# Kernel optimization log

Measured on AMD Instinct MI355X. Metric: run time of the kernel, lower is better.

Reference implementation:

```python
import jax
import jax.numpy as jnp
from jax import lax
import numpy as np

D_MODEL = 4096
BATCH = 2
SEQ = 4096
DEPTH = 2

MEM_LEN = 256
CONV_W = 4
RMS_EPS = 1e-6
W_A = D_MODEL // 2
NB_A = 8
BS_A = W_A // NB_A
LRU_C = 8.0
W_B = D_MODEL // 2
N_B = 64
H_B = W_B // N_B
R_W = 96
R_A = 96
RWKV_GN_EPS = 64e-5
B_SHIFT_W = 3 * W_B + R_W + R_A
W_C = D_MODEL // 2
H_C = 4
DV_C = W_C // H_C
DQK_C = DV_C // 2
QK_W = H_C * DQK_C
CHUNK = 64
MLSTM_GN_EPS = 1e-6
H_X = 4
DH_X = 128
W_X = H_X * DH_X
N_BRANCH = 4
IN_SIZES = (W_A, W_A, B_SHIFT_W, W_B, 2 * QK_W, W_C, W_C, W_C, 2 * H_C, W_X, W_X, N_BRANCH * D_MODEL)
C_IN = sum(IN_SIZES)


F32 = jnp.float32


def rmsnorm(x, g, eps=RMS_EPS):
    xf = x.astype(F32)
    y = xf * lax.rsqrt(jnp.mean(xf * xf, axis=-1, keepdims=True) + eps)
    return (y * g.astype(F32)).astype(x.dtype)


def head_layernorm(y, w, b, eps):
    mu = jnp.mean(y, axis=-1, keepdims=True)
    yc = y - mu
    var = jnp.mean(yc * yc, axis=-1, keepdims=True)
    out = (yc * lax.rsqrt(var + eps)).reshape(y.shape[0], y.shape[1], -1) * w.astype(F32)
    if b is not None:
        out = out + b.astype(F32)
    return out


def causal_dwconv(u, w, b):
    k_w = w.shape[0]
    s = u.shape[1]
    up = jnp.pad(u, ((0, 0), (k_w - 1, 0), (0, 0)))
    return sum(up[:, j:j + s] * w[j] for j in range(k_w)) + b


def token_shift(p, mu):
    prev = jnp.pad(p, ((0, 0), (1, 0), (0, 0)))[:, :-1]
    return p + (prev - p) * mu


def _lin_combine(left, right):
    a1, b1 = left
    a2, b2 = right
    return a1 * a2, a2 * b1 + b2


def rg_lru_branch(u_in, gate, conv_w, conv_b, w_a, b_a, w_x, b_x, lam):
    bsz, s, _ = u_in.shape
    u = causal_dwconv(u_in, conv_w, conv_b)
    ub = u.reshape(bsz, s, NB_A, BS_A)
    r = jax.nn.sigmoid(jnp.einsum('bsnc,ncd->bsnd', ub, w_a).reshape(bsz, s, W_A) + b_a)
    i = jax.nn.sigmoid(jnp.einsum('bsnc,ncd->bsnd', ub, w_x).reshape(bsz, s, W_A) + b_x)
    log_a = (-LRU_C * r.astype(F32) * jax.nn.softplus(-lam.astype(F32)))
    a = jnp.exp(log_a)
    mult = jnp.sqrt(-jnp.expm1(2.0 * log_a))
    bterm = mult * (i * u).astype(F32)
    _, h = lax.associative_scan(_lin_combine, (a, bterm), axis=1)
    return (h * jax.nn.silu(gate.astype(F32))).astype(u_in.dtype)


def rwkv7_branch(p, gate, mu, w0, w_up, a0, a_up, k_k, k_a, r_k, gn_w, gn_b):
    bsz, s, _ = p.shape
    q = token_shift(p, mu)
    r, k, v, wd, ad = jnp.split(q, [W_B, 2 * W_B, 3 * W_B, 3 * W_B + R_W], axis=-1)
    w_log = -jax.nn.softplus(-(w0 + jnp.tanh(wd) @ w_up)) - 0.5
    decay = jnp.exp(-jnp.exp(w_log.astype(F32)))
    a = jax.nn.sigmoid(a0 + ad @ a_up)

    def heads(t):
        return t.astype(F32).reshape(bsz, s, H_B, N_B)

    r, k, v, decay, a = heads(r), heads(k), heads(v), heads(decay), heads(a)
    kk = k * k_k.astype(F32).reshape(H_B, N_B)
    kk = kk / jnp.maximum(jnp.sqrt(jnp.sum(kk * kk, axis=-1, keepdims=True)), 1e-12)
    k = k * (1.0 + (a - 1.0) * k_a.astype(F32).reshape(H_B, N_B))
    kka = kk * a

    def step(state, inp):
        r_t, w_t, k_t, v_t, kk_t, kka_t = inp
        sa = jnp.einsum('bhij,bhj->bhi', state, kk_t)
        state = (state * w_t[:, :, None, :] - sa[..., None] * kka_t[:, :, None, :]
                 + v_t[..., None] * k_t[:, :, None, :])
        return state, jnp.einsum('bhij,bhj->bhi', state, r_t)

    xs = tuple(jnp.moveaxis(t, 1, 0) for t in (r, decay, k, v, kk, kka))
    state0 = jnp.zeros((bsz, H_B, N_B, N_B), F32)
    _, y = lax.scan(step, state0, xs)
    y = head_layernorm(jnp.moveaxis(y, 0, 1), gn_w, gn_b, RWKV_GN_EPS)
    bonus = (jnp.sum(r * k * r_k.astype(F32), axis=-1, keepdims=True) * v).reshape(bsz, s, W_B)
    return ((y + bonus) * jax.nn.silu(gate.astype(F32))).astype(p.dtype)


def mlstm_branch(qk_in, v_in, o_in, gate, if_in, conv_w, conv_b, b_i, b_f, gn_w):
    bsz, s, _ = v_in.shape
    n_chunks = s // CHUNK
    qk = jax.nn.silu(causal_dwconv(qk_in, conv_w, conv_b))
    q, k = jnp.split(qk, 2, axis=-1)
    q = q.reshape(bsz, s, H_C, DQK_C)
    k = k.reshape(bsz, s, H_C, DQK_C) * (DQK_C ** -0.5)
    v = v_in.reshape(bsz, s, H_C, DV_C)
    i_pre, f_pre = jnp.split(if_in, 2, axis=-1)
    log_i = (i_pre + b_i).astype(F32)
    log_f = jax.nn.log_sigmoid((f_pre + b_f).astype(F32))

    def to_chunks(t):
        t = t.astype(F32).reshape(bsz, n_chunks, CHUNK, H_C, *t.shape[3:])
        return jnp.moveaxis(t, (1, 3), (0, 2))

    causal = jnp.tril(jnp.ones((CHUNK, CHUNK), dtype=bool))

    def chunk_step(carry, inp):
        c_st, n_st, m_st = carry
        qc, kc, vc, li, lf = inp
        bcum = jnp.cumsum(lf, axis=-1)
        g_tot = bcum[..., -1]
        dmat = bcum[..., :, None] - bcum[..., None, :] + li[..., None, :]
        dmat = jnp.where(causal, dmat, -jnp.inf)
        inter = bcum + m_st[..., None]
        m_t = jnp.maximum(inter, jnp.max(dmat, axis=-1))
        w_intra = jnp.exp(dmat - m_t[..., None])
        w_inter = jnp.exp(inter - m_t)
        sc = jnp.einsum('bhld,bhsd->bhls', qc, kc) * w_intra
        num = (w_inter[..., None] * jnp.einsum('bhld,bhde->bhle', qc, c_st)
               + jnp.einsum('bhls,bhse->bhle', sc, vc))
        den = w_inter * jnp.einsum('bhld,bhd->bhl', qc, n_st) + jnp.sum(sc, axis=-1)
        h = num / jnp.maximum(jnp.abs(den), jnp.exp(-m_t))[..., None]
        le = g_tot[..., None] - bcum + li
        m_new = jnp.maximum(g_tot + m_st, jnp.max(le, axis=-1))
        keep = jnp.exp(g_tot + m_st - m_new)
        wk = jnp.exp(le - m_new[..., None])
        c_st = keep[..., None, None] * c_st + jnp.einsum('bhs,bhsd,bhse->bhde', wk, kc, vc)
        n_st = keep[..., None] * n_st + jnp.einsum('bhs,bhsd->bhd', wk, kc)
        return (c_st, n_st, m_new), h

    c0 = jnp.zeros((bsz, H_C, DQK_C, DV_C), F32)
    n0 = jnp.zeros((bsz, H_C, DQK_C), F32)
    m0 = jnp.full((bsz, H_C), -jnp.inf, F32)
    _, h = lax.scan(chunk_step, (c0, n0, m0), tuple(to_chunks(t) for t in (q, k, v, log_i, log_f)))
    h = jnp.moveaxis(h, (0, 2), (1, 3)).reshape(bsz, s, H_C, DV_C)
    o = jax.nn.sigmoid(o_in.astype(F32)).reshape(bsz, s, H_C, DV_C)
    hn = head_layernorm(h * o, gn_w, None, MLSTM_GN_EPS)
    return (hn * jax.nn.silu(gate.astype(F32))).astype(v_in.dtype)


def memory_xattn_branch(q_in, gate, mem_n, w_kv):
    bsz, s, _ = q_in.shape
    m_len = mem_n.shape[1]
    k, v = jnp.split(mem_n @ w_kv, 2, axis=-1)
    k = k.reshape(bsz, m_len, H_X, DH_X)
    v = v.reshape(bsz, m_len, H_X, DH_X)
    q = q_in.reshape(bsz, s, H_X, DH_X)
    logits = jnp.einsum('bshd,bmhd->bhsm', q, k).astype(F32) * (DH_X ** -0.5)
    probs = jax.nn.softmax(logits, axis=-1).astype(v.dtype)
    o = jnp.einsum('bhsm,bmhd->bshd', probs, v).reshape(bsz, s, W_X)
    return (o * jax.nn.silu(gate)).astype(q_in.dtype)


def hybrid_layer(x, mem, norm_g, mem_norm_g, w_in,
                 lru_conv_w, lru_conv_b, lru_wa, lru_ba, lru_wx, lru_bx, lru_lambda,
                 rwkv_mu, rwkv_w0, rwkv_w_up, rwkv_a0, rwkv_a_up, rwkv_k_k, rwkv_k_a, rwkv_r_k,
                 rwkv_gn_w, rwkv_gn_b,
                 mlstm_conv_w, mlstm_conv_b, mlstm_b_i, mlstm_b_f, mlstm_gn_w,
                 xattn_w_kv, w_branch_a, w_branch_b, w_branch_c, w_branch_x, w_out):
    bsz, s, d = x.shape
    h = rmsnorm(x, norm_g)
    proj = h @ w_in
    cuts = [int(c) for c in np.cumsum(IN_SIZES)[:-1]]
    (a_x, a_g, b_s, b_g, c_qk, c_v, c_o, c_g, c_if, x_q, x_g,
     gate_logits) = jnp.split(proj, cuts, axis=-1)
    y_a = rg_lru_branch(a_x, a_g, lru_conv_w, lru_conv_b, lru_wa, lru_ba, lru_wx, lru_bx, lru_lambda)
    y_b = rwkv7_branch(b_s, b_g, rwkv_mu, rwkv_w0, rwkv_w_up, rwkv_a0, rwkv_a_up,
                       rwkv_k_k, rwkv_k_a, rwkv_r_k, rwkv_gn_w, rwkv_gn_b)
    y_c = mlstm_branch(c_qk, c_v, c_o, c_g, c_if, mlstm_conv_w, mlstm_conv_b,
                       mlstm_b_i, mlstm_b_f, mlstm_gn_w)
    y_x = memory_xattn_branch(x_q, x_g, rmsnorm(mem, mem_norm_g), xattn_w_kv)
    gates = jax.nn.sigmoid(gate_logits.reshape(bsz, s, N_BRANCH, d))
    merged = (gates[:, :, 0] * (y_a @ w_branch_a) + gates[:, :, 1] * (y_b @ w_branch_b)
              + gates[:, :, 2] * (y_c @ w_branch_c) + gates[:, :, 3] * (y_x @ w_branch_x))
    return x + merged @ w_out


def setup_inputs(seed: int = 0) -> dict:
    key = jax.random.key(seed)
    ks = iter(jax.random.split(key, 40))
    L, D = DEPTH, D_MODEL

    def nrm(shape, scale):
        return scale * jax.random.normal(next(ks), shape, F32)

    def uni(shape, lo, hi):
        return jax.random.uniform(next(ks), shape, F32, lo, hi)

    u_lru = uni((L, W_A), 0.9, 0.999) ** (1.0 / LRU_C)
    lru_lambda = jnp.log(u_lru) - jnp.log1p(-u_lru)
    return {
        'x': nrm((BATCH, SEQ, D), 1.0),
        'mem': nrm((BATCH, MEM_LEN, D), 1.0),
        'norm_g': 1.0 + nrm((L, D), 0.01),
        'mem_norm_g': 1.0 + nrm((L, D), 0.01),
        'w_in': nrm((L, D, C_IN), D ** -0.5),
        'lru_conv_w': nrm((L, CONV_W, W_A), CONV_W ** -0.5),
        'lru_conv_b': nrm((L, W_A), 0.01),
        'lru_wa': nrm((L, NB_A, BS_A, BS_A), BS_A ** -0.5),
        'lru_ba': nrm((L, W_A), 0.01),
        'lru_wx': nrm((L, NB_A, BS_A, BS_A), BS_A ** -0.5),
        'lru_bx': nrm((L, W_A), 0.01),
        'lru_lambda': lru_lambda,
        'rwkv_mu': uni((L, B_SHIFT_W), 0.0, 1.0),
        'rwkv_w0': uni((L, W_B), -6.0, -1.0),
        'rwkv_w_up': nrm((L, R_W, W_B), 0.5 * R_W ** -0.5),
        'rwkv_a0': nrm((L, W_B), 0.1),
        'rwkv_a_up': nrm((L, R_A, W_B), R_A ** -0.5),
        'rwkv_k_k': 0.85 + nrm((L, W_B), 0.05),
        'rwkv_k_a': 1.0 + nrm((L, W_B), 0.05),
        'rwkv_r_k': nrm((L, H_B, N_B), 0.1),
        'rwkv_gn_w': 1.0 + nrm((L, W_B), 0.01),
        'rwkv_gn_b': nrm((L, W_B), 0.01),
        'mlstm_conv_w': nrm((L, CONV_W, 2 * QK_W), CONV_W ** -0.5),
        'mlstm_conv_b': nrm((L, 2 * QK_W), 0.01),
        'mlstm_b_i': nrm((L, H_C), 0.1),
        'mlstm_b_f': uni((L, H_C), 3.0, 6.0),
        'mlstm_gn_w': 1.0 + nrm((L, W_C), 0.01),
        'xattn_w_kv': nrm((L, D, 2 * W_X), D ** -0.5),
        'w_branch_a': nrm((L, W_A, D), W_A ** -0.5),
        'w_branch_b': nrm((L, W_B, D), W_B ** -0.5),
        'w_branch_c': nrm((L, W_C, D), W_C ** -0.5),
        'w_branch_x': nrm((L, W_X, D), W_X ** -0.5),
# ... rest of the reference not shown
```

## Files before the change

kernel.hip:

```cpp
#include <hip/hip_runtime.h>
#include <cstdio>
#include <cstdint>

#ifndef MK_PER_PHASE
#define MK_PER_PHASE 0
#endif

#define LAS __attribute__((address_space(3)))
#define GAS __attribute__((address_space(1)))
typedef unsigned short bf16;
typedef short bf16x8 __attribute__((ext_vector_type(8)));
typedef short s16x4 __attribute__((ext_vector_type(4)));
typedef float f32x4 __attribute__((ext_vector_type(4)));
typedef float f32x2 __attribute__((ext_vector_type(2)));
typedef unsigned u32x4 __attribute__((ext_vector_type(4)));
typedef unsigned u32x2 __attribute__((ext_vector_type(2)));
typedef int i32x4 __attribute__((ext_vector_type(4)));

constexpr int D = 4096, NBATCH = 2, SEQ = 4096, M = NBATCH * SEQ, DEPTH = 2, MEML = 256, MM = NBATCH * MEML;
constexpr int CIN = 38088;
constexpr int NPJ = 38400;
constexpr int PC_AX = 0, PC_AG = 2048, PC_BR = 4096, PC_BK = 6144, PC_BV = 8192, PC_BWD = 10240, PC_BAD = 10368, PC_BG = 10496,
              PC_CQK = 12544, PC_CV = 14592, PC_CG = 16640, PC_XQ = 18688, PC_XG = 19200, PC_IF = 19712, PC_CO = 19968, PC_GATE = 22016;
constexpr int PN_IF = PC_IF / 256;
// ... 351 lines not shown
            for (int m = 0; m < 4; ++m) { const int row = row0 + ai * 128 + m * 16; float d8[8], a8[8];
#pragma unroll
                for (int n = 0; n < 2; ++n)
#pragma unroll
                    for (int j = 0; j < 4; ++j) { const int q = 4 * n + j;
                        const float wl = -softplusf_(-(cw0[q] + acc[ai][0][m][n][j])) - 0.5f; d8[q] = __expf(-__expf(wl)); a8[q] = sigm(ca0[q] + acc[ai][1][m][n][j]); }
                float* pd = WDEC + ((((size_t)((row >> 12) * 32 + (ch0 >> 6)) * SEQ + (row & (SEQ - 1))) * 5 + 1) * 64 + (ch0 & 63)); float* pa = AA + (size_t)row * 2048 + ch0;
                *(f32x4*)pd = (f32x4){d8[0], d8[1], d8[2], d8[3]}; *(f32x4*)(pd + 4) = (f32x4){d8[4], d8[5], d8[6], d8[7]};
                *(f32x4*)pa = (f32x4){a8[0], a8[1], a8[2], a8[3]}; *(f32x4*)(pa + 4) = (f32x4){a8[4], a8[5], a8[6], a8[7]};
            }
    }
};
__device__ __forceinline__ void gl2_issue(u32x4& a0, u32x4& a1, const void* pa, unsigned voff) {
    asm volatile("s_nop 4\n\tglobal_load_dwordx4 %0, %2, %3\n\tglobal_load_dwordx4 %1, %2, %3 offset:256" : "=&v"(a0), "=&v"(a1) : "v"(voff), "s"(pa) : "memory"); }
__device__ __forceinline__ void gl4f_issue(u32x4& a0, u32x4& a1, u32x4& a2, u32x4& a3, const void* pa, unsigned voff) {
    asm volatile("s_nop 4\n\tglobal_load_dwordx4 %0, %4, %5\n\tglobal_load_dwordx4 %1, %4, %5 offset:64\n\tglobal_load_dwordx4 %2, %4, %5 offset:512\n\tglobal_load_dwordx4 %3, %4, %5 offset:576"
                 : "=&v"(a0), "=&v"(a1), "=&v"(a2), "=&v"(a3) : "v"(voff), "s"(pa) : "memory"); }
#define GL_WAIT8(g) asm volatile("s_waitcnt vmcnt(0)" : "+v"(g[0]), "+v"(g[1]), "+v"(g[2]), "+v"(g[3]), "+v"(g[4]), "+v"(g[5]), "+v"(g[6]), "+v"(g[7]) :: "memory")
#define GL_WAIT16(g) asm volatile("s_waitcnt vmcnt(0)" : "+v"(g[0]), "+v"(g[1]), "+v"(g[2]), "+v"(g[3]), "+v"(g[4]), "+v"(g[5]), "+v"(g[6]), "+v"(g[7]), \
                                  "+v"(g[8]), "+v"(g[9]), "+v"(g[10]), "+v"(g[11]), "+v"(g[12]), "+v"(g[13]), "+v"(g[14]), "+v"(g[15]) :: "memory")
struct EpiMerge {
    static constexpr bool PERM = true, HOOK = true;
    const bf16* GL; bf16* O; static constexpr int ldg = NPJ;
    __device__ __forceinline__ void hook(f32x4 (&acc)[2][2][4][2], const pg8::Unit& u, int br, int wr, int wc, int fr, int fq) const {
        const unsigned voff = (unsigned)(fr * (ldg * 2) + (wc * 32 + 8 * fq) * 2);
        const char* base = (const char*)GL + ((size_t)(u.pm * 256 + wr * 64) * ldg + br * 4096 + u.pn * 256) * 2;
#pragma unroll
        for (int ai = 0; ai < 2; ++ai) { u32x4 g[16];
#pragma unroll
            for (int m = 0; m < 4; ++m) { const char* pm_ = base + (size_t)(ai * 128 + m * 16) * (ldg * 2); gl2_issue(g[4 * m], g[4 * m + 1], pm_, voff); gl2_issue(g[4 * m + 2], g[4 * m + 3], pm_ + 8192, voff); }
            GL_WAIT16(g);
#pragma unroll
            for (int m = 0; m < 4; ++m)
#pragma unroll
                for (int bj = 0; bj < 2; ++bj) { float f0[8], f1[8]; unpack8(g[4 * m + bj], f0); unpack8(g[4 * m + 2 + bj], f1);
#pragma unroll
                    for (int n = 0; n < 2; ++n)
#pragma unroll
                        for (int j = 0; j < 4; ++j) { const int q = 4 * n + j; acc[ai][bj][m][n][j] *= (1.0f + __expf(-f1[q])) * __builtin_amdgcn_rcpf(1.0f + __expf(-f0[q])); } } }
    }
    __device__ __forceinline__ void operator()(const f32x4 (&acc)[2][2][4][2], const pg8::Unit& u, int wr, int wc, int fr, int fq) const {
        const int row0 = u.pm * 256 + wr * 64 + fr, col0 = u.pn * 256 + wc * 32 + 8 * fq;
        const unsigned voff = (unsigned)(fr * (ldg * 2) + (wc * 32 + 8 * fq) * 2);
        const char* base = (const char*)GL + ((size_t)(u.pm * 256 + wr * 64) * ldg + 3 * 4096 + u.pn * 256) * 2;
#pragma unroll
        for (int ai = 0; ai < 2; ++ai) { u32x4 g[8];
#pragma unroll
            for (int m = 0; m < 4; ++m) gl2_issue(g[2 * m], g[2 * m + 1], base + (size_t)(ai * 128 + m * 16) * (ldg * 2), voff);
            GL_WAIT8(g);
#pragma unroll
            for (int m = 0; m < 4; ++m) { const int row = row0 + ai * 128 + m * 16;
#pragma unroll
                for (int bj = 0; bj < 2; ++bj) { float f[8]; unpack8(g[2 * m + bj], f);
                    const f32x4 v0 = acc[ai][bj][m][0], v1 = acc[ai][bj][m][1];
                    u32x4 w; w.x = cvt_pk_bf16(v0[0] * sigm(f[0]), v0[1] * sigm(f[1])); w.y = cvt_pk_bf16(v0[2] * sigm(f[2]), v0[3] * sigm(f[3]));
                    w.z = cvt_pk_bf16(v1[0] * sigm(f[4]), v1[1] * sigm(f[5])); w.w = cvt_pk_bf16(v1[2] * sigm(f[6]), v1[3] * sigm(f[7]));
                    *(u32x4*)(O + (size_t)row * 4096 + col0 + bj * 128) = w; } } }
    }
};
struct EpiOut {
    static constexpr bool PERM = false, HOOK = false;
    const float* XI; float* XO;
    __device__ __forceinline__ void operator()(const f32x4 (&acc)[2][2][4][2], const pg8::Unit& u, int wr, int wc, int fr, int fq) const {
        const int row0 = u.pm * 256 + wr * 64 + fr, col0 = u.pn * 256 + wc * 32 + 4 * fq;
        const unsigned voff = (unsigned)(fr * 16384 + (wc * 32 + 4 * fq) * 4);
        const char* base = (const char*)XI + ((size_t)(u.pm * 256 + wr * 64) * 4096 + u.pn * 256) * 4;
#pragma unroll
        for (int ai = 0; ai < 2; ++ai) { u32x4 g[16];
#pragma unroll
            for (int m = 0; m < 4; ++m) gl4f_issue(g[4 * m], g[4 * m + 1], g[4 * m + 2], g[4 * m + 3], base + (size_t)(ai * 128 + m * 16) * 16384, voff);
            GL_WAIT16(g);
#pragma unroll
            for (int m = 0; m < 4; ++m) { const size_t off = (size_t)(row0 + ai * 128 + m * 16) * 4096 + col0;
#pragma unroll
                for (int bj = 0; bj < 2; ++bj)
#pragma unroll
                    for (int n = 0; n < 2; ++n) { const f32x4 xi = __builtin_bit_cast(f32x4, g[4 * m + 2 * bj + n]); *(f32x4*)(XO + off + bj * 128 + n * 16) = xi + acc[ai][bj][m][n]; } } }
    }
};

struct Frame { LAS unsigned char* lds; int tid, lane, wave, bid, nblk; };
__device__ __forceinline__ Frame reframe(const Frame& G) { Frame F; F.lds = G.lds; F.wave = opaque_s(G.wave); F.lane = lane_id(); F.tid = F.wave * 64 + F.lane; F.bid = opaque_s(G.bid); F.nblk = opaque_s(G.nblk); return F; }

__device__ __forceinline__ void tr_item(const float* W, size_t ldw, bf16* WT, size_t ldt, LAS float* scr, int k0, int n0, int lane) {
    float tv[32];
#pragma unroll
    for (int i = 0; i < 32; ++i) tv[i] = W[(size_t)(k0 + 2 * i + (lane >> 5)) * ldw + n0 + (lane & 31)];
#pragma unroll
    for (int i = 0; i < 32; ++i) scr[(2 * i + (lane >> 5)) * 33 + (lane & 31)] = tv[i];
    LDS_WAIT(); asm volatile("" ::: "memory");
    const int c = lane & 7;
#pragma unroll
    for (int j = 0; j < 4; ++j) { const int n = (lane >> 3) + 8 * j; const LAS float* s = scr + (8 * c) * 33 + n;
        u32x4 o; o.x = pk2(s[0 * 33], s[1 * 33]); o.y = pk2(s[2 * 33], s[3 * 33]); o.z = pk2(s[4 * 33], s[5 * 33]); o.w = pk2(s[6 * 33], s[7 * 33]);
        *(u32x4*)(WT + (size_t)(n0 + n) * ldt + k0 + 8 * c) = o; }
    LDS_WAIT(); asm volatile("" ::: "memory");
}
__device__ __forceinline__ void tr_job(const Frame& F, const float* W, size_t ldw, int K, int ncols, bf16* WT, size_t ldt) {
    LAS float* scr = (LAS float*)(F.lds + F.wave * 16384);
    const int gw = F.bid * NWAVES + F.wave, NGW = F.nblk * NWAVES, nb = ncols / 32, items = (K / 64) * nb;
    for (int it = gw; it < items; it += NGW) tr_item(W, ldw, WT, ldt, scr, 64 * (it / nb), 32 * (it % nb), F.lane);
}
__device__ __forceinline__ void tr8_item(const float* W, size_t ldw, signed char* WT, const unsigned* cmax, LAS float* scr, int k0, int n0, int lane) {
    float tv[32];
#pragma unroll
    for (int i = 0; i < 32; ++i) tv[i] = W[(size_t)(k0 + 2 * i + (lane >> 5)) * ldw + n0 + (lane & 31)];
#pragma unroll
    for (int i = 0; i < 32; ++i) scr[(2 * i + (lane >> 5)) * 33 + (lane & 31)] = tv[i];
    LDS_WAIT(); asm volatile("" ::: "memory");
    const int n = lane >> 1, hh = lane & 1; const float am = __uint_as_float(cmax[n0 + n]); const float inv = am > 0.f ? 127.0f / am : 0.f;
#pragma unroll
    for (int c = 0; c < 2; ++c) { const LAS float* sp = scr + (32 * hh + 16 * c) * 33 + n; unsigned wq[4];
#pragma unroll
        for (int q = 0; q < 4; ++q) { const int a0 = (int)rintf(sp[(4 * q) * 33] * inv), a1 = (int)rintf(sp[(4 * q + 1) * 33] * inv), a2 = (int)rintf(sp[(4 * q + 2) * 33] * inv), a3 = (int)rintf(sp[(4 * q + 3) * 33] * inv);
            wq[q] = (unsigned)(a0 & 255) | ((unsigned)(a1 & 255) << 8) | ((unsigned)(a2 & 255) << 16) | ((unsigned)(a3 & 255) << 24); }
        *(u32x4*)(WT + (size_t)(n0 + n) * 4096 + k0 + 32 * hh + 16 * c) = (u32x4){wq[0], wq[1], wq[2], wq[3]}; }
    LDS_WAIT(); asm volatile("" ::: "memory");
}
__device__ __forceinline__ void tr8_job(const Frame& F, const float* W, size_t ldw, int K, int ncols, signed char* WT, const unsigned* cmax) {
    LAS float* scr = (LAS float*)(F.lds + F.wave * 16384);
    const int gw = F.bid * NWAVES + F.wave, NGW = F.nblk * NWAVES, nb = ncols / 32, items = (K / 64) * nb;
    for (int it = gw; it < items; it += NGW) tr8_item(W, ldw, WT, cmax, scr, 64 * (it / nb), 32 * (it % nb), F.lane);
}
__device__ __forceinline__ void phase_gate_absmax(const Frame& F0) {
    const Frame F = reframe(F0);
    unsigned* cmax = (unsigned*)(KWS() + WS_CTL) + CW_CMAX;
    const int gw = F.bid * NWAVES + F.wave, NGW = F.nblk * NWAVES, lane = F.lane, c4 = lane & 15, rsub = lane >> 4;
    for (int it = gw; it < DEPTH * (N8 / 64) * 32; it += NGW) { const int l = it / ((N8 / 64) * 32), g64 = (it >> 5) % (N8 / 64), kc = it & 31;
        const float* w = KIN(I_WIN) + (size_t)l * 4096 * CIN + (size_t)(kc * 128 + rsub) * CIN + (g64 < 32 ? 16576 + g64 * 64 : 21704 + (g64 - 32) * 64) + 4 * c4;
        f32x4 m = (f32x4){0.f, 0.f, 0.f, 0.f};
        for (int i0 = 0; i0 < 32; i0 += 16) { f32x4 tv[16];
#pragma unroll
            for (int i = 0; i < 16; ++i) tv[i] = *(const f32x4*)(w + (size_t)(4 * (i0 + i)) * CIN);
            asm volatile("" : "+v"(tv[0]), "+v"(tv[1]), "+v"(tv[2]), "+v"(tv[3]), "+v"(tv[4]), "+v"(tv[5]), "+v"(tv[6]), "+v"(tv[7]), "+v"(tv[8]), "+v"(tv[9]), "+v"(tv[10]), "+v"(tv[11]), "+v"(tv[12]), "+v"(tv[13]), "+v"(tv[14]), "+v"(tv[15]) :: "memory");
#pragma unroll
            for (int i = 0; i < 16; ++i) { m.x = fmaxf(m.x, fabsf(tv[i].x)); m.y = fmaxf(m.y, fabsf(tv[i].y)); m.z = fmaxf(m.z, fabsf(tv[i].z)); m.w = fmaxf(m.w, fabsf(tv[i].w)); } }
#pragma unroll
        for (int q = 0; q < 4; ++q) { float v = m[q]; v = fmaxf(v, __shfl_xor(v, 16)); v = fmaxf(v, __shfl_xor(v, 32)); m[q] = v; }
        if (lane < 16) { unsigned* cp = cmax + l * N8 + g64 * 64 + 4 * c4; atomicMax(cp, __float_as_uint(m.x)); atomicMax(cp + 1, __float_as_uint(m.y)); atomicMax(cp + 2, __float_as_uint(m.z)); atomicMax(cp + 3, __float_as_uint(m.w)); } }
}
__device__ __forceinline__ void rms_row_bf16(const float* x, const float* g, bf16* o, int lane, signed char* q8 = nullptr, float* qs = nullptr) {
    const f32x4* xr = (const f32x4*)x + lane; const f32x4* gr = (const f32x4*)g + lane; f32x4 v[16], gv[16]; float ss = 0.f;
#pragma unroll
    for (int j = 0; j < 16; ++j) v[j] = xr[64 * j];
#pragma unroll
    for (int j = 0; j < 16; ++j) gv[j] = gr[64 * j];
    asm volatile("" ::: "memory");
#pragma unroll
    for (int j = 0; j < 16; ++j) ss += (v[j].x * v[j].x + v[j].y * v[j].y) + (v[j].z * v[j].z + v[j].w * v[j].w);
    const float r = rsqrtf(wave_sum(ss) * (1.0f / 4096.0f) + 1e-6f);
    u32x2* o8 = (u32x2*)o + lane; float am = 0.f;
#pragma unroll
    for (int j = 0; j < 16; ++j) { const f32x4 gg = gv[j]; v[j] = (f32x4){v[j].x * r * gg.x, v[j].y * r * gg.y, v[j].z * r * gg.z, v[j].w * r * gg.w};
        u32x2 w; w.x = pk2(v[j].x, v[j].y); w.y = pk2(v[j].z, v[j].w); o8[64 * j] = w;
        am = fmaxf(fmaxf(am, fmaxf(fabsf(v[j].x), fabsf(v[j].y))), fmaxf(fabsf(v[j].z), fabsf(v[j].w))); }
    if (q8 != nullptr) {
        am = row16_max(am); am = fmaxf(am, __shfl_xor(am, 16)); am = fmaxf(am, __shfl_xor(am, 32));
        const float inv = am > 0.f ? 127.0f / am : 0.f; unsigned* q4 = (unsigned*)q8 + lane;
#pragma unroll
        for (int j = 0; j < 16; ++j) { const int a0 = (int)rintf(v[j].x * inv), a1 = (int)rintf(v[j].y * inv), a2 = (int)rintf(v[j].z * inv), a3 = (int)rintf(v[j].w * inv);
            q4[64 * j] = (unsigned)(a0 & 255) | ((unsigned)(a1 & 255) << 8) | ((unsigned)(a2 & 255) << 16) | ((unsigned)(a3 & 255) << 24); }
        if (lane == 0) *qs = am * (1.0f / 127.0f); }
}
__device__ __forceinline__ void rms_row_f32(const float* x, const float* g, float* o, int lane) {
    const f32x4* xr = (const f32x4*)x + lane; const f32x4* gr = (const f32x4*)g + lane; f32x4 v[16], gv[16]; float ss = 0.f;
#pragma unroll
    for (int j = 0; j < 16; ++j) v[j] = xr[64 * j];
#pragma unroll
    for (int j = 0; j < 16; ++j) gv[j] = gr[64 * j];
    asm volatile("" ::: "memory");
#pragma unroll
    for (int j = 0; j < 16; ++j) ss += (v[j].x * v[j].x + v[j].y * v[j].y) + (v[j].z * v[j].z + v[j].w * v[j].w);
    const float r = rsqrtf(wave_sum(ss) * (1.0f / 4096.0f) + 1e-6f);
    f32x4* o4 = (f32x4*)o + lane;
#pragma unroll
    for (int j = 0; j < 16; ++j) { const f32x4 gg = gv[j]; o4[64 * j] = (f32x4){v[j].x * r * gg.x, v[j].y * r * gg.y, v[j].z * r * gg.z, v[j].w * r * gg.w}; }
}

__device__ __forceinline__ void phase_convert_layer(const Frame& F0, int l, const int parts, const int vb, const int nvb) {
    Frame F = reframe(F0); F.bid = vb; F.nblk = nvb;
    unsigned char* wl = KWS() + WS_W + (size_t)l * SZ_WLAYER;
    bf16* WIN = (bf16*)(wl + WO_WIN); bf16* WCAT = (bf16*)(wl + WO_WCAT); bf16* WOUT = (bf16*)(wl + WO_WOUT); bf16* WKV = (bf16*)(wl + WO_WKV); bf16* WG = (bf16*)(wl + WO_WG); bf16* WL = (bf16*)(wl + WO_WL);
    const float* win = KIN(I_WIN) + (size_t)l * 4096 * CIN;
    if (parts & 2) {
    tr_job(F, win + 0, CIN, 4096, 4096, WIN + (size_t)0 * 4096, 4096);
    tr_job(F, win + 4096, CIN, 4096, 6144, WIN + (size_t)PC_BR * 4096, 4096);
    tr_job(F, win + 10240, CIN, 4096, 96, WIN + (size_t)PC_BWD * 4096, 4096);
    tr_job(F, win + 10336, CIN, 4096, 96, WIN + (size_t)PC_BAD * 4096, 4096);
    tr_job(F, win + 10432, CIN, 4096, 2048, WIN + (size_t)PC_BG * 4096, 4096);
    tr_job(F, win + 12480, CIN, 4096, 4096, WIN + (size_t)PC_CQK * 4096, 4096);
    tr_job(F, win + 18624, CIN, 4096, 2048, WIN + (size_t)PC_CG * 4096, 4096);
    tr_job(F, win + 20680, CIN, 4096, 1024, WIN + (size_t)PC_XQ * 4096, 4096);
    tr8_job(F, win + 16576, CIN, 4096, 2048, (signed char*)(WIN + (size_t)PC_I8 * 4096), (const unsigned*)(KWS() + WS_CTL) + CW_CMAX + l * N8);
    tr8_job(F, win + 21704, CIN, 4096, NGATE, (signed char*)(WIN + (size_t)PC_I8 * 4096) + (size_t)2048 * 4096, (const unsigned*)(KWS() + WS_CTL) + CW_CMAX + l * N8 + 2048);
    tr_job(F, KIN(I_WBA) + (size_t)l * 2048 * 4096, 4096, 2048, 4096, WCAT + YC_A, KCAT);
    tr_job(F, KIN(I_WBB) + (size_t)l * 2048 * 4096, 4096, 2048, 4096, WCAT + YC_B, KCAT);
    tr_job(F, KIN(I_WBC) + (size_t)l * 2048 * 4096, 4096, 2048, 4096, WCAT + YC_C, KCAT);
    tr_job(F, KIN(I_WBX) + (size_t)l * 512 * 4096, 4096, 512, 4096, WCAT + YC_X, KCAT);
    tr_job(F, KIN(I_WOUT) + (size_t)l * 4096 * 4096, 4096, 4096, 4096, WOUT, 4096);
    }
    if (parts & 1) tr_job(F, KIN(I_WKV) + (size_t)l * 4096 * 1024, 1024, 4096, 1024, WKV, 4096);
    if (parts & 2) {
    const size_t gt = (size_t)F.bid * NTHREADS + F.tid, NGT = (size_t)F.nblk * NTHREADS;
    for (size_t i = gt; i < (size_t)8 * 4096; i += NGT) { const int j = (int)(i >> 12), k = (int)(i & 4095); WIN[(size_t)(PC_IF + j) * 4096 + k] = (bf16)f2bf(win[(size_t)k * CIN + 20672 + j]); }
    for (size_t i = gt; i < (size_t)(32 + 32 + 248) * 4096; i += NGT) { const int r = (int)(i >> 12), k = (int)(i & 4095);
// ... 227 lines not shown
                    Sa0 = sa2 * P2(CUR.nk, 0) + (via * P2(CUR.kv, 0) + Sa0 * P2(CUR.wv, 0)); Sa1 = sa2 * P2(CUR.nk, 1) + (via * P2(CUR.kv, 1) + Sa1 * P2(CUR.wv, 1)); \
                    Sb0 = sb2 * P2(CUR.nk, 0) + (vib * P2(CUR.kv, 0) + Sb0 * P2(CUR.wv, 0)); Sb1 = sb2 * P2(CUR.nk, 1) + (vib * P2(CUR.kv, 1) + Sb1 * P2(CUR.wv, 1)); \
                    const f32x2 qa = Sa0 * P2(CUR.rv, 0) + Sa1 * P2(CUR.rv, 1), qb = Sb0 * P2(CUR.rv, 0) + Sb1 * P2(CUR.rv, 1); \
                    ya[(s_) & 3] = qa.x + qa.y; yb[(s_) & 3] = qb.x + qb.y; } while (0)
#define RW_G4(g4) do { \
                    float ya[4], yb[4]; \
                    RW_STEP(A_, B_, g4 * 4 + 0); RW_STEP(B_, A_, g4 * 4 + 1); RW_STEP(A_, B_, g4 * 4 + 2); RW_STEP(B_, A_, g4 * 4 + 3); \
                      \
                    const bool o1 = cg & 1, o2 = cg & 2; \
                    const float uA = (o1 ? ya[1] : ya[0]) + dpp_mov<0xB1>(o1 ? ya[0] : ya[1]), uB = (o1 ? ya[3] : ya[2]) + dpp_mov<0xB1>(o1 ? ya[2] : ya[3]); \
                    const float wA = (o1 ? yb[1] : yb[0]) + dpp_mov<0xB1>(o1 ? yb[0] : yb[1]), wB = (o1 ? yb[3] : yb[2]) + dpp_mov<0xB1>(o1 ? yb[2] : yb[3]); \
                    float ysa = (o2 ? uB : uA) + dpp_mov<0x4E>(o2 ? uA : uB), ysb = (o2 ? wB : wA) + dpp_mov<0x4E>(o2 ? wA : wB); \
                    ysa += dpp_mov<0x114>(ysa); ysb += dpp_mov<0x114>(ysb); \
                    ysa += dpp_mov<0x118>(ysa); ysb += dpp_mov<0x118>(ysb); \
                    if (cg >= 12) *(f32x2*)(yo + (size_t)(g4) * 4 * 2048) = (f32x2){ysa, ysb}; } while (0)
                RW_G4(0); RW_G4(1); RW_G4(2); RW_G4(3); RW_G4(4); RW_G4(5); RW_G4(6); RW_G4(7);
                static_assert(RW_CH == 32, "eight groups of four steps");
#undef RW_G4
#undef RW_STEP
#undef P2
            }
            VM_WAIT(); __syncthreads();
        }
#undef RW_DMA
    }
}

__device__ __forceinline__ void phase_rwkv_post(const Frame& F0, int l) {
    const Frame F = reframe(F0);
    const float* __restrict__ YR = (const float*)(KWS() + WS_YR); const float* __restrict__ VV = (const float*)(KWS() + WS_VV); const float* __restrict__ BON = (const float*)(KWS() + WS_BON);
    const bf16* __restrict__ PROJ = (const bf16*)(KWS() + WS_PROJ); bf16* __restrict__ Y = (bf16*)(KWS() + WS_Y);
    const float* gw_ = KIN(I_GNW) + (size_t)l * 2048; const float* gb_ = KIN(I_GNB) + (size_t)l * 2048;
    const int gw = F.bid * NWAVES + F.wave, NGW = F.nblk * NWAVES, lane = F.lane;
    const int hq = gw & 7, ch = hq * 256 + lane * 4, h = hq * 4 + (lane >> 4);
    const f32x4 w4 = *(const f32x4*)(gw_ + ch), b4 = *(const f32x4*)(gb_ + ch);
    struct PostIn { f32x4 y, v; float bon; u32x2 g; };
    auto pload = [&](const int it, PostIn& x) { const int t = it >> 3; x.y = *(const f32x4*)(YR + (size_t)t * 2048 + ch); x.v = *(const f32x4*)(VV + (size_t)t * 2048 + ch); x.bon = BON[(size_t)t * 32 + h]; x.g = *(const u32x2*)(PROJ + (size_t)t * NPJ + PC_BG + ch); };
    auto pcomp = [&](const int it, const PostIn& x) { const int t = it >> 3; const f32x4 y = x.y, v = x.v, g = bf4_unpack(x.g); const float bon = x.bon;
        const float mean = row16_sum((y.x + y.y) + (y.z + y.w)) * (1.0f / 64.0f); const f32x4 d = y - mean;
        const float var = row16_sum((d.x * d.x + d.y * d.y) + (d.z * d.z + d.w * d.w)) * (1.0f / 64.0f); const float rs = rsqrtf(var + 64e-5f);
        const f32x4 o = (d * rs * w4 + b4 + v * bon);
        u32x2 pk; pk.x = pk2(o.x * siluf_(g.x), o.y * siluf_(g.y)); pk.y = pk2(o.z * siluf_(g.z), o.w * siluf_(g.w));
        *(u32x2*)(Y + (size_t)t * KCAT + YC_B + ch) = pk; };
    int it = gw;
    for (; it + 3 * NGW < M * 8; it += 4 * NGW) { PostIn x0, x1, x2, x3; pload(it, x0); pload(it + NGW, x1); pload(it + 2 * NGW, x2); pload(it + 3 * NGW, x3);
        pcomp(it, x0); pcomp(it + NGW, x1); pcomp(it + 2 * NGW, x2); pcomp(it + 3 * NGW, x3); }
    for (; it < M * 8; it += NGW) { PostIn x0; pload(it, x0); pcomp(it, x0); }
}
__device__ __forceinline__ void phase_mlstm_post(const Frame& F0, int l) {
    const Frame F = reframe(F0);
    const float* __restrict__ HC = (const float*)(KWS() + WS_HC); const bf16* __restrict__ PROJ = (const bf16*)(KWS() + WS_PROJ); bf16* __restrict__ Y = (bf16*)(KWS() + WS_Y);
    const float* gw_ = KIN(I_MGNW) + (size_t)l * 2048;
    const int gw = F.bid * NWAVES + F.wave, NGW = F.nblk * NWAVES, lane = F.lane;
#pragma unroll 2
    for (int it = gw; it < M * 4; it += NGW) { const int t = it >> 2, hd = it & 3, ch = hd * 512 + lane * 8;
        const f32x4 v0 = *(const f32x4*)(HC + (size_t)t * 2048 + ch), v1 = *(const f32x4*)(HC + (size_t)t * 2048 + ch + 4);
        float x[8] = {v0.x, v0.y, v0.z, v0.w, v1.x, v1.y, v1.z, v1.w}; float s = 0.f;
#pragma unroll
        for (int q = 0; q < 8; ++q) s += x[q];
        const float mean = wave_sum(s) * (1.0f / 512.0f); float s2 = 0.f;
#pragma unroll
        for (int q = 0; q < 8; ++q) { x[q] -= mean; s2 += x[q] * x[q]; }
        const float rstd = rsqrtf(wave_sum(s2) * (1.0f / 512.0f) + 1e-6f);
        const u32x4 gg = *(const u32x4*)(PROJ + (size_t)t * NPJ + PC_CG + ch); float gf[8]; unpack8(gg, gf); float o[8];
#pragma unroll
        for (int q = 0; q < 8; ++q) o[q] = x[q] * rstd * gw_[ch + q] * siluf_(gf[q]);
        u32x4 w; w.x = pk2(o[0], o[1]); w.y = pk2(o[2], o[3]); w.z = pk2(o[4], o[5]); w.w = pk2(o[6], o[7]);
        *(u32x4*)(Y + (size_t)t * KCAT + YC_C + ch) = w; }
}

__device__ __forceinline__ s16x4 tr16(const LAS unsigned char* p) { return __builtin_bit_cast(s16x4, __builtin_amdgcn_ds_read_tr16_b64_v4i16((LAS s16x4*)p)); }
constexpr int ML_SROW = 80;
constexpr int ML_K = 0, ML_V = 3 * 16384, ML_S = ML_V + 3 * 32768, ML_G = ML_S + 64 * ML_SROW, ML_DEN = ML_G + 1024, ML_END = ML_DEN + 512;
static_assert(ML_END <= RING_BYTES, "mLSTM LDS");
__device__ __forceinline__ void xattn_item(const Frame& F, int l, const int item);
__device__ __forceinline__ int ml_vswz(int row) { return ((row & 3) << 1) | (((row >> 3) & 1) << 3); }
__device__ __forceinline__ void phase_mlstm(const Frame& F0, int l, unsigned* queue, const int lim_lo = 0, const int lim_hi = 1 << 30) {
    const Frame F = reframe(F0);
    const bf16* PROJ = (const bf16*)(KWS() + WS_PROJ); const bf16* QC = (const bf16*)(KWS() + WS_QC); const bf16* KC = (const bf16*)(KWS() + WS_KC);
    const float* G = (const float*)(KWS() + WS_SCAL); const float* MX = G + (size_t)M * 4; const float* MT = MX + (size_t)M * 4; float* HC = (float*)(KWS() + WS_HC);
    LAS unsigned char* lds = F.lds; LAS float* denl = (LAS float*)(lds + ML_DEN);
    const int tid = F.tid, lane = F.lane, w = F.wave, l15 = lane & 15, lg = lane >> 4, rt = w >> 1, ctp = w & 1;
    volatile LAS unsigned* qslot = (volatile LAS unsigned*)(F.lds + MISC_OFF);
    const bool affine = (lim_lo == 0) && (lim_hi == (1 << 30)); bool ml_left = affine;
    for (;;) {
        __syncthreads();
        if (tid == 0) { unsigned it = 0xffffffffu;
            if (ml_left) { const unsigned x = xb_xcc_id() & 7u;
                for (unsigned j = 0; j < 8u; ++j) { const unsigned sidx = (x + j) & 7u; const unsigned t = __hip_atomic_fetch_add(queue + 8 + sidx, 1u, __ATOMIC_RELAXED, __HIP_MEMORY_SCOPE_AGENT); if (t < 64u) { it = (t << 3) | sidx; break; } }
                if (it == 0xffffffffu) ml_left = false; }
            if (it == 0xffffffffu) it = (affine ? 512u : 0u) + __hip_atomic_fetch_add(queue, 1u, __ATOMIC_RELAXED, __HIP_MEMORY_SCOPE_AGENT);
            qslot[0] = it; }
        __syncthreads();
        const int item = (int)qslot[0] + lim_lo; if (item >= lim_hi || item >= 1024 + ((CONV1_IN_QUEUE && l == 0) ? CONV_NVB : 0)) break;
        if (item >= 1024) { phase_convert_layer(F, 1, 2, item - 1024, CONV_NVB); continue; }
        if (item >= 768) { scan2_item(F, item - 768); continue; }
        if (item >= 512) { xattn_item(F, l, item - 512); continue; }
        const int qt = 63 - (item >> 3), b = (item >> 2) & 1, hd = item & 3, t0 = qt * 64; const size_t rowb = (size_t)b * SEQ;
        const int tq = opaque_v(lane);
        const int q15 = tq & 15, qg = tq >> 4;
        bf16x8 qf[8];
#pragma unroll
        for (int ks = 0; ks < 8; ++ks) qf[ks] = *(const bf16x8*)(QC + (rowb + t0 + 16 * rt + q15) * 1024 + hd * 256 + 32 * ks + 8 * qg);
        float mxr[4];
#pragma unroll
        for (int j = 0; j < 4; ++j) mxr[j] = MX[(rowb + t0 + 16 * rt + qg * 4 + j) * 4 + hd];
        f32x4 num[4][4];
#pragma unroll
        for (int r4 = 0; r4 < 4; ++r4)
#pragma unroll
            for (int c4 = 0; c4 < 4; ++c4) num[r4][c4] = (f32x4){0.f, 0.f, 0.f, 0.f};
        float dacc[4] = {0.f, 0.f, 0.f, 0.f};
        asm volatile("s_waitcnt vmcnt(0)" ::: "memory");
        asm volatile("" : "+v"(qf[0]), "+v"(qf[1]), "+v"(qf[2]), "+v"(qf[3]), "+v"(qf[4]), "+v"(qf[5]), "+v"(qf[6]), "+v"(qf[7]));
        asm volatile("" : "+v"(mxr[0]), "+v"(mxr[1]), "+v"(mxr[2]), "+v"(mxr[3]));
#define ML_DMA_KV(kt_, bf_) do { const int s0_ = (kt_) * 32; const char* kb_ = (const char*)KC + ((rowb + s0_) * 1024 + hd * 256) * 2; const char* vb_ = (const char*)PROJ + ((rowb + s0_) * NPJ + PC_CV + hd * 512) * 2; \
            _Pragma("unroll") for (int i = 0; i < 2; ++i) { const int pc = w * 2 + i, row = 2 * pc + (lane >> 5), p = lane & 31; \
                __builtin_amdgcn_global_load_lds((const unsigned*)(kb_ + (size_t)row * 2048 + ((p ^ (row & 15)) * 16)), (LAS unsigned*)(lds + ML_K + (bf_) * 16384 + pc * 1024), 16, 0, 0); } \
            _Pragma("unroll") for (int i = 0; i < 4; ++i) { const int row = w * 4 + i; \
                __builtin_amdgcn_global_load_lds((const unsigned*)(vb_ + (size_t)row * (NPJ * 2) + ((lane ^ ml_vswz(row)) * 16)), (LAS unsigned*)(lds + ML_V + (bf_) * 32768 + row * 1024), 16, 0, 0); } \
            if (w == 0) __builtin_amdgcn_global_load_lds((const unsigned*)(G + (rowb + s0_ + (lane & 31)) * 4 + hd), (LAS unsigned*)(lds + ML_G + (bf_) * 256), 4, 0, 0); } while (0)
        const int nkt = 2 * qt + 2;
        ML_DMA_KV(0, 0); ML_DMA_KV(1, 1);
        int buf = 0;
        for (int kt = 0; kt < nkt; ++kt) {
            const int s0 = kt * 32;
            if (kt + 1 < nkt) { if (w == 0) asm volatile("s_waitcnt vmcnt(7) lgkmcnt(0)" ::: "memory"); else asm volatile("s_waitcnt vmcnt(6) lgkmcnt(0)" ::: "memory"); }
            else asm volatile("s_waitcnt vmcnt(0) lgkmcnt(0)" ::: "memory");
            __builtin_amdgcn_s_barrier(); asm volatile("" ::: "memory");
            { const int bf2 = buf >= 1 ? buf - 1 : 2; if (kt + 2 < nkt) ML_DMA_KV(kt + 2, bf2); }
            const LAS unsigned char* kb = lds + ML_K + buf * 16384; const LAS unsigned char* vbuf = lds + ML_V + buf * 32768; const LAS float* gl = (const LAS float*)(lds + ML_G + buf * 256);
            f32x4 sacc = (f32x4){0.f, 0.f, 0.f, 0.f};
            { bf16x8 kf[8];
#pragma unroll
              for (int ks = 0; ks < 8; ++ks) { const int r = 16 * ctp + l15; kf[ks] = *(const LAS bf16x8*)(kb + r * 512 + (((4 * ks + lg) ^ (r & 15)) * 16)); }
              asm volatile("" : "+v"(kf[0]), "+v"(kf[1]), "+v"(kf[2]), "+v"(kf[3]), "+v"(kf[4]), "+v"(kf[5]), "+v"(kf[6]), "+v"(kf[7]));
              f32x4 sacc1 = (f32x4){0.f, 0.f, 0.f, 0.f};
#pragma unroll
              for (int ks = 0; ks < 8; ks += 2) { sacc = __builtin_amdgcn_mfma_f32_16x16x32_bf16(qf[ks], kf[ks], sacc, 0, 0, 0); sacc1 = __builtin_amdgcn_mfma_f32_16x16x32_bf16(qf[ks + 1], kf[ks + 1], sacc1, 0, 0, 0); }
              sacc += sacc1; }
            { const int sl = 16 * ctp + l15; const float gs = gl[sl];
#pragma unroll
                for (int j = 0; j < 4; ++j) { const int tl = 16 * rt + lg * 4 + j;
                    const float wgt = (s0 + sl <= t0 + tl) ? __expf(gs - mxr[j]) : 0.f; const float val = sacc[j] * wgt;
                    *(LAS unsigned short*)(lds + ML_S + tl * ML_SROW + sl * 2) = (unsigned short)f2bf(val);
                    dacc[j] += row16_sum(val); } }
            asm volatile("s_waitcnt lgkmcnt(0)" ::: "memory"); __builtin_amdgcn_s_barrier(); asm volatile("" ::: "memory");
            { bf16x8 afr[4];
#pragma unroll
                for (int r4 = 0; r4 < 4; ++r4) afr[r4] = *(const LAS bf16x8*)(lds + ML_S + (16 * r4 + l15) * ML_SROW + (8 * lg) * 2);
                unsigned va[4];
#pragma unroll
                for (int c4 = 0; c4 < 4; ++c4) { const int r = 8 * lg + (l15 >> 2), ch = 8 * w + 2 * c4 + ((l15 & 3) >> 1); va[c4] = (unsigned)(size_t)(vbuf + r * 1024 + ((ch ^ ml_vswz(r)) * 16) + (l15 & 1) * 8); }
                s16x4 lo[4], hi[4];
                asm volatile("ds_read_b64_tr_b16 %0, %8\n\tds_read_b64_tr_b16 %1, %8 offset:4096\n\tds_read_b64_tr_b16 %2, %9\n\tds_read_b64_tr_b16 %3, %9 offset:4096\n\t"
                             "ds_read_b64_tr_b16 %4, %10\n\tds_read_b64_tr_b16 %5, %10 offset:4096\n\tds_read_b64_tr_b16 %6, %11\n\tds_read_b64_tr_b16 %7, %11 offset:4096\n\ts_waitcnt lgkmcnt(0)"
                             : "=&v"(lo[0]), "=&v"(hi[0]), "=&v"(lo[1]), "=&v"(hi[1]), "=&v"(lo[2]), "=&v"(hi[2]), "=&v"(lo[3]), "=&v"(hi[3]) : "v"(va[0]), "v"(va[1]), "v"(va[2]), "v"(va[3]) : "memory");
#pragma unroll
                for (int c4 = 0; c4 < 4; ++c4) { const bf16x8 bfr = __builtin_shufflevector(lo[c4], hi[c4], 0, 1, 2, 3, 4, 5, 6, 7);
#pragma unroll
                    for (int r4 = 0; r4 < 4; ++r4) num[r4][c4] = __builtin_amdgcn_mfma_f32_16x16x32_bf16(afr[r4], bfr, num[r4][c4], 0, 0, 0); } }
            buf = buf == 2 ? 0 : buf + 1;
        }
#undef ML_DMA_KV
        if (l15 == 0) {
#pragma unroll
            for (int j = 0; j < 4; ++j) denl[(16 * rt + lg * 4 + j) * 2 + ctp] = dacc[j]; }
        __syncthreads();
        { unsigned short co[4][4][4]; float mtv[4][4];
#pragma unroll
          for (int r4 = 0; r4 < 4; ++r4)
#pragma unroll
            for (int j = 0; j < 4; ++j) { const size_t row = rowb + t0 + 16 * r4 + lg * 4 + j; mtv[r4][j] = MT[row * 4 + hd];
#pragma unroll
                for (int c4 = 0; c4 < 4; ++c4) co[r4][j][c4] = PROJ[row * NPJ + PC_CO + hd * 512 + 64 * w + 16 * c4 + l15]; }
#pragma unroll
// ... 222 lines not shown
```

Measured before the change: 7.277 ms.

## Double-buffer weight transpose loads and interleave layer-1 conversion with mLSTM queue

The weight-transpose and int8-quantise jobs now load two items' worth of data into registers before processing them, so global-load latency for the second item overlaps with the LDS transpose of the first. Separately, the mLSTM phase's work queue gets a dedicated counter for layer-1 weight conversion items. These are alternated with mLSTM items instead of being drained only after everything else, and the affine path terminates explicitly once the generic queue is exhausted. This is meant to spread conversion bandwidth across the compute-bound mLSTM phase, at the cost of more registers and extra atomic traffic.

Measured after the change: 7.208 ms. No clear change (-1.0%).

```diff
diff --git a/kernel.hip b/kernel.hip
--- a/kernel.hip
+++ b/kernel.hip
@@ -457,10 +457,12 @@
 struct Frame { LAS unsigned char* lds; int tid, lane, wave, bid, nblk; };
 __device__ __forceinline__ Frame reframe(const Frame& G) { Frame F; F.lds = G.lds; F.wave = opaque_s(G.wave); F.lane = lane_id(); F.tid = F.wave * 64 + F.lane; F.bid = opaque_s(G.bid); F.nblk = opaque_s(G.nblk); return F; }
 
-__device__ __forceinline__ void tr_item(const float* W, size_t ldw, bf16* WT, size_t ldt, LAS float* scr, int k0, int n0, int lane) {
-    float tv[32];
+#define TR_PIN16(a, o) asm volatile("" : "+v"(a[o]), "+v"(a[o + 1]), "+v"(a[o + 2]), "+v"(a[o + 3]), "+v"(a[o + 4]), "+v"(a[o + 5]), "+v"(a[o + 6]), "+v"(a[o + 7]), "+v"(a[o + 8]), "+v"(a[o + 9]), "+v"(a[o + 10]), "+v"(a[o + 11]), "+v"(a[o + 12]), "+v"(a[o + 13]), "+v"(a[o + 14]), "+v"(a[o + 15]) :: "memory")
+__device__ __forceinline__ void tr_load(float (&tv)[32], const float* W, size_t ldw, int k0, int n0, int lane) {
 #pragma unroll
     for (int i = 0; i < 32; ++i) tv[i] = W[(size_t)(k0 + 2 * i + (lane >> 5)) * ldw + n0 + (lane & 31)];
+}
+__device__ __forceinline__ void tr_item(const float (&tv)[32], bf16* WT, size_t ldt, LAS float* scr, int k0, int n0, int lane) {
 #pragma unroll
     for (int i = 0; i < 32; ++i) scr[(2 * i + (lane >> 5)) * 33 + (lane & 31)] = tv[i];
     LDS_WAIT(); asm volatile("" ::: "memory");
@@ -474,12 +476,13 @@
 __device__ __forceinline__ void tr_job(const Frame& F, const float* W, size_t ldw, int K, int ncols, bf16* WT, size_t ldt) {
     LAS float* scr = (LAS float*)(F.lds + F.wave * 16384);
     const int gw = F.bid * NWAVES + F.wave, NGW = F.nblk * NWAVES, nb = ncols / 32, items = (K / 64) * nb;
-    for (int it = gw; it < items; it += NGW) tr_item(W, ldw, WT, ldt, scr, 64 * (it / nb), 32 * (it % nb), F.lane);
-}
-__device__ __forceinline__ void tr8_item(const float* W, size_t ldw, signed char* WT, const unsigned* cmax, LAS float* scr, int k0, int n0, int lane) {
-    float tv[32];
-#pragma unroll
-    for (int i = 0; i < 32; ++i) tv[i] = W[(size_t)(k0 + 2 * i + (lane >> 5)) * ldw + n0 + (lane & 31)];
+    for (int it = gw; it < items; it += 2 * NGW) { float tv[32], tn[32]; const int nx = it + NGW, nc = nx < items ? nx : it;
+        tr_load(tv, W, ldw, 64 * (it / nb), 32 * (it % nb), F.lane); tr_load(tn, W, ldw, 64 * (nc / nb), 32 * (nc % nb), F.lane);
+        TR_PIN16(tv, 0); TR_PIN16(tv, 16);
+        tr_item(tv, WT, ldt, scr, 64 * (it / nb), 32 * (it % nb), F.lane);
+        if (nx < items) tr_item(tn, WT, ldt, scr, 64 * (nx / nb), 32 * (nx % nb), F.lane); }
+}
+__device__ __forceinline__ void tr8_item(const float (&tv)[32], signed char* WT, const unsigned* cmax, LAS float* scr, int k0, int n0, int lane) {
 #pragma unroll
     for (int i = 0; i < 32; ++i) scr[(2 * i + (lane >> 5)) * 33 + (lane & 31)] = tv[i];
     LDS_WAIT(); asm volatile("" ::: "memory");
@@ -495,7 +498,11 @@
 __device__ __forceinline__ void tr8_job(const Frame& F, const float* W, size_t ldw, int K, int ncols, signed char* WT, const unsigned* cmax) {
     LAS float* scr = (LAS float*)(F.lds + F.wave * 16384);
     const int gw = F.bid * NWAVES + F.wave, NGW = F.nblk * NWAVES, nb = ncols / 32, items = (K / 64) * nb;
-    for (int it = gw; it < items; it += NGW) tr8_item(W, ldw, WT, cmax, scr, 64 * (it / nb), 32 * (it % nb), F.lane);
+    for (int it = gw; it < items; it += 2 * NGW) { float tv[32], tn[32]; const int nx = it + NGW, nc = nx < items ? nx : it;
+        tr_load(tv, W, ldw, 64 * (it / nb), 32 * (it % nb), F.lane); tr_load(tn, W, ldw, 64 * (nc / nb), 32 * (nc % nb), F.lane);
+        TR_PIN16(tv, 0); TR_PIN16(tv, 16);
+        tr8_item(tv, WT, cmax, scr, 64 * (it / nb), 32 * (it % nb), F.lane);
+        if (nx < items) tr8_item(tn, WT, cmax, scr, 64 * (nx / nb), 32 * (nx % nb), F.lane); }
 }
 __device__ __forceinline__ void phase_gate_absmax(const Frame& F0) {
     const Frame F = reframe(F0);
@@ -889,16 +896,20 @@
     LAS unsigned char* lds = F.lds; LAS float* denl = (LAS float*)(lds + ML_DEN);
     const int tid = F.tid, lane = F.lane, w = F.wave, l15 = lane & 15, lg = lane >> 4, rt = w >> 1, ctp = w & 1;
     volatile LAS unsigned* qslot = (volatile LAS unsigned*)(F.lds + MISC_OFF);
-    const bool affine = (lim_lo == 0) && (lim_hi == (1 << 30)); bool ml_left = affine;
+    const bool affine = (lim_lo == 0) && (lim_hi == (1 << 30)); bool ml_left = affine, cv_left = affine && CONV1_IN_QUEUE && (l == 0), flip = false;
     for (;;) {
         __syncthreads();
         if (tid == 0) { unsigned it = 0xffffffffu;
-            if (ml_left) { const unsigned x = xb_xcc_id() & 7u;
+            if (cv_left && (flip || !ml_left)) { const unsigned t = __hip_atomic_fetch_add(queue + 16, 1u, __ATOMIC_RELAXED, __HIP_MEMORY_SCOPE_AGENT); if (t < (unsigned)CONV_NVB) it = 1024u + t; else cv_left = false; }
+            if (it == 0xffffffffu && ml_left) { const unsigned x = xb_xcc_id() & 7u;
                 for (unsigned j = 0; j < 8u; ++j) { const unsigned sidx = (x + j) & 7u; const unsigned t = __hip_atomic_fetch_add(queue + 8 + sidx, 1u, __ATOMIC_RELAXED, __HIP_MEMORY_SCOPE_AGENT); if (t < 64u) { it = (t << 3) | sidx; break; } }
                 if (it == 0xffffffffu) ml_left = false; }
-            if (it == 0xffffffffu) it = (affine ? 512u : 0u) + __hip_atomic_fetch_add(queue, 1u, __ATOMIC_RELAXED, __HIP_MEMORY_SCOPE_AGENT);
+            if (it == 0xffffffffu && cv_left) { const unsigned t = __hip_atomic_fetch_add(queue + 16, 1u, __ATOMIC_RELAXED, __HIP_MEMORY_SCOPE_AGENT); if (t < (unsigned)CONV_NVB) it = 1024u + t; else cv_left = false; }
+            flip = !flip;
+            if (it == 0xffffffffu) { const unsigned t = __hip_atomic_fetch_add(queue, 1u, __ATOMIC_RELAXED, __HIP_MEMORY_SCOPE_AGENT); it = affine ? (t < 512u ? 512u + t : 0xfffffffeu) : t; }
             qslot[0] = it; }
         __syncthreads();
+        if (affine && qslot[0] == 0xfffffffeu) break;
         const int item = (int)qslot[0] + lim_lo; if (item >= lim_hi || item >= 1024 + ((CONV1_IN_QUEUE && l == 0) ? CONV_NVB : 0)) break;
         if (item >= 1024) { phase_convert_layer(F, 1, 2, item - 1024, CONV_NVB); continue; }
         if (item >= 768) { scan2_item(F, item - 768); continue; }
```
